# Optimization experiments

Hardware: AMD Instinct MI355X
Metric: run time of the kernel (lower is better)

## Reference

```python
import math
import jax, jax.numpy as jnp
from jax import lax
import numpy as np

D_MODEL = 2048
BATCH = 2
SEQ = 4096
DEPTH = 2

CHUNK = 64
QBLOCK = 128
N_EVEN = (DEPTH + 1) // 2
N_ODD = DEPTH // 2
EPS = 1e-6

H_A = 8
DH_A = 128
H_B = 4
DK_B = 128
DV_B = 2 * DK_B
NUM_BUCKETS = 32
MAX_DISTANCE = 128
H_C = 4
DK_C = 128
DV_C = 2 * DK_C
ROPE_BASE = 10000.0
D_D = 1024
G_D = 4
SGU_LEN = 128
D_FF = 5632
CONV_WIDTH = 3

AB_IN = 3 * H_A * DH_A + 2 * H_B * 2 * DK_B + H_B * DV_B
AB_WIDTH = H_A * DH_A + H_B * DV_B
CD_IN = 2 * H_C * DK_C + 2 * H_C * DV_C + 2 * D_D
CD_WIDTH = H_C * DV_C + D_D


def _rmsnorm(x, g):
    x32 = x.astype(jnp.float32)
    y = x32 * lax.rsqrt(jnp.mean(x32 * x32, axis=-1, keepdims=True) + EPS)
    return (y * g.astype(jnp.float32)).astype(x.dtype)


def _layernorm(x, g, b):
    x32 = x.astype(jnp.float32)
    mu = jnp.mean(x32, axis=-1, keepdims=True)
    var = jnp.mean(jnp.square(x32 - mu), axis=-1, keepdims=True)
    y = (x32 - mu) * lax.rsqrt(var + EPS)
    return (y * g.astype(jnp.float32) + b.astype(jnp.float32)).astype(x.dtype)


def _heads(t, n_heads, dh):
    b, s, _ = t.shape
    return t.reshape(b, s, n_heads, dh).transpose(0, 2, 1, 3)


def _merge_heads(t):
    b, h, s, d = t.shape
    return t.transpose(0, 2, 1, 3).reshape(b, s, h * d)


def _rel_bucket(rel):
    nb = NUM_BUCKETS // 2
    max_exact = nb // 2
    ret = jnp.where(rel > 0, nb, 0)
    n = jnp.abs(rel)
    n_f = jnp.maximum(n, 1).astype(jnp.float32)
    large = max_exact + (jnp.log(n_f / max_exact) / math.log(MAX_DISTANCE / max_exact)
                         * (nb - max_exact)).astype(jnp.int32)
    large = jnp.minimum(large, nb - 1)
    return ret + jnp.where(n < max_exact, n, large)


def _stick_breaking(q, k, v):
    b, h, s, dh = q.shape
    scale = dh ** -0.5
    kpos = jnp.arange(s)

    def block(i):
        start = i * QBLOCK
        qpos = start + jnp.arange(QBLOCK)
        q_blk = lax.dynamic_slice_in_dim(q, start, QBLOCK, axis=2)
        z = jnp.einsum('bhqd,bhkd->bhqk', q_blk, k).astype(jnp.float32) * scale
        earlier = kpos[None, :] < qpos[:, None]
        log_1m = jnp.where(earlier, jax.nn.log_sigmoid(-z), 0.0)
        after = lax.cumsum(log_1m, axis=3, reverse=True) - log_1m
        w = jnp.where(earlier, jnp.exp(jax.nn.log_sigmoid(z) + after), 0.0)
        return jnp.einsum('bhqk,bhkd->bhqd', w.astype(v.dtype), v)

    out = lax.map(block, jnp.arange(s // QBLOCK))
    return out.transpose(1, 2, 0, 3, 4).reshape(b, h, s, dh)


def _diff_attention(q1, q2, k1, k2, v, rel_bias, lam):
    b, h, s, dk = q1.shape
    dv = v.shape[-1]
    scale = dk ** -0.5
    kpos = jnp.arange(s)

    def block(i):
        start = i * QBLOCK
        qpos = start + jnp.arange(QBLOCK)
        bucket = _rel_bucket(kpos[None, :] - qpos[:, None])
        bias = jnp.transpose(rel_bias[bucket], (2, 0, 1)).astype(jnp.float32)
        allowed = (kpos[None, :] // CHUNK) <= (qpos[:, None] // CHUNK)

        def probs(qq, kk):
            q_blk = lax.dynamic_slice_in_dim(qq, start, QBLOCK, axis=2)
            logits = jnp.einsum('bhqd,bhkd->bhqk', q_blk, kk).astype(jnp.float32) * scale + bias
            return jax.nn.softmax(jnp.where(allowed, logits, -jnp.inf), axis=-1)

        a = probs(q1, k1) - lam * probs(q2, k2)
        return jnp.einsum('bhqk,bhkd->bhqd', a.astype(v.dtype), v)

    out = lax.map(block, jnp.arange(s // QBLOCK))
    return out.transpose(1, 2, 0, 3, 4).reshape(b, h, s, dv)


def _rotary(t):
    s, d = t.shape[2], t.shape[3]
    inv_freq = ROPE_BASE ** (-jnp.arange(0, d, 2, dtype=jnp.float32) / d)
    ang = jnp.arange(s, dtype=jnp.float32)[:, None] * inv_freq[None, :]
    cos = jnp.concatenate([jnp.cos(ang), jnp.cos(ang)], axis=-1)
    sin = jnp.concatenate([jnp.sin(ang), jnp.sin(ang)], axis=-1)
    t1, t2 = jnp.split(t, 2, axis=-1)
    return t * cos + jnp.concatenate([-t2, t1], axis=-1) * sin


def _retention(q, k, v):
    b, h, s, dk = q.shape
    dv = v.shape[-1]
    n = s // CHUNK
    log_g = jnp.log(1.0 - 2.0 ** (-5.0 - jnp.arange(h, dtype=jnp.float32)))
    idx = jnp.arange(CHUNK, dtype=jnp.float32)
    intra_decay = jnp.exp(log_g[:, None, None] * jnp.abs(idx[:, None] - idx[None, :]))
    q_decay = jnp.exp(log_g[:, None] * (idx + 1.0))
    k_decay = jnp.exp(log_g[:, None] * (CHUNK - 1.0 - idx))
    chunk_decay = jnp.exp(log_g * CHUNK)

    qc = q.reshape(b, h, n, CHUNK, dk)
    kc = k.reshape(b, h, n, CHUNK, dk)
    vc = v.reshape(b, h, n, CHUNK, dv)
    scores = jnp.einsum('bhncd,bhnmd->bhncm', qc, kc) * intra_decay[None, :, None]
    intra = jnp.einsum('bhncm,bhnme->bhnce', scores, vc)
    kv = jnp.einsum('bhncd,bhnce->bhnde', kc * k_decay[None, :, None, :, None], vc)

    def step(state, kv_n):
        return chunk_decay[None, :, None, None] * state + kv_n, state

    _, prev = lax.scan(step, jnp.zeros((b, h, dk, dv), jnp.float32),
                       kv.transpose(2, 0, 1, 3, 4))
    cross = jnp.einsum('bhncd,nbhde->bhnce', qc, prev) * q_decay[None, :, None, :, None]
    return (intra + cross).reshape(b, h, s, dv)


def _spatial_gate(v, w_s, b_s):
    b, s, _ = v.shape
    vg = v.reshape(b, s // SGU_LEN, SGU_LEN, G_D, D_D // G_D)
    pos = jnp.arange(SGU_LEN)
    mask = (pos[None, :] // CHUNK) <= (pos[:, None] // CHUNK)
    w = jnp.where(mask[None], w_s, 0.0)
    out = jnp.einsum('gij,bnjgc->bnigc', w, vg) + b_s.T[None, None, :, :, None]
    return out.reshape(b, s, D_D)


def _mixer_ab(h, w_in, w_out, rel_bias, lam_vecs, subln_g, lam_init):
    b, s, _ = h.shape
    p = h @ w_in
    sa = H_A * DH_A
    sbq = H_B * 2 * DK_B
    qa, ka, va, qb, kb, vb = jnp.split(
        p, np.cumsum([sa, sa, sa, sbq, sbq])[:5].tolist(), axis=-1)
    o_a = _stick_breaking(_heads(qa, H_A, DH_A), _heads(ka, H_A, DH_A), _heads(va, H_A, DH_A))
    qb = qb.reshape(b, s, H_B, 2, DK_B).transpose(0, 2, 3, 1, 4)
    kb = kb.reshape(b, s, H_B, 2, DK_B).transpose(0, 2, 3, 1, 4)
    lv = lam_vecs.astype(jnp.float32)
    lam = jnp.exp(jnp.sum(lv[0] * lv[1])) - jnp.exp(jnp.sum(lv[2] * lv[3])) + lam_init
    o_b = _diff_attention(qb[:, :, 0], qb[:, :, 1], kb[:, :, 0], kb[:, :, 1],
                          _heads(vb, H_B, DV_B), rel_bias, lam)
    o_b = _rmsnorm(o_b, subln_g) * (1.0 - lam_init)
    return jnp.concatenate([_merge_heads(o_a), _merge_heads(o_b)], axis=-1) @ w_out


def _mixer_cd(h, w_in, w_out, ret_norm_g, ln_g, ln_b, sgu_w, sgu_b):
    sq = H_C * DK_C
    sv = H_C * DV_C
    qc, kc, vc, gc, zd = jnp.split(
        h @ w_in, np.cumsum([sq, sq, sv, sv])[:4].tolist(), axis=-1)
    q = _rotary(_heads(qc, H_C, DK_C).astype(jnp.float32)) * (DK_C ** -0.5)
    k = _rotary(_heads(kc, H_C, DK_C).astype(jnp.float32))
    y = _retention(q, k, _heads(vc, H_C, DV_C).astype(jnp.float32))
    y = _rmsnorm(y, ret_norm_g).astype(h.dtype)
    o_c = jax.nn.silu(gc) * _merge_heads(y)
    u, v = jnp.split(jax.nn.gelu(zd), 2, axis=-1)
    o_d = u * _spatial_gate(_layernorm(v, ln_g, ln_b), sgu_w, sgu_b)
    return jnp.concatenate([o_c, o_d], axis=-1) @ w_out


def _conv_ffn(h, w_up, conv_w, conv_b, w_down):
    s = h.shape[1]
    up = h @ w_up
    padded = jnp.pad(up, ((0, 0), (CONV_WIDTH - 1, 0), (0, 0)))
    c = conv_b + sum(conv_w[j] * padded[:, j:j + s] for j in range(CONV_WIDTH))
    a, g = jnp.split(c, 2, axis=-1)
    return (jax.nn.silu(g) * a) @ w_down


def setup_inputs(seed: int = 0) -> dict:
    key = jax.random.key(seed)
    ks = jax.random.split(key, 20)
    nrm = jax.random.normal
    f32 = jnp.float32
    return {
        "x": nrm(ks[0], (BATCH, SEQ, D_MODEL), f32),
        "norm_mix_g": 1.0 + 0.02 * nrm(ks[1], (DEPTH, D_MODEL), f32),
        "norm_ffn_g": 1.0 + 0.02 * nrm(ks[2], (DEPTH, D_MODEL), f32),
        "final_norm_g": 1.0 + 0.02 * nrm(ks[3], (D_MODEL,), f32),
        "rel_bias": 0.2 * nrm(ks[4], (NUM_BUCKETS, H_B), f32),
        "ab_w_in": nrm(ks[5], (N_EVEN, D_MODEL, AB_IN), f32) * D_MODEL ** -0.5,
        "ab_w_out": nrm(ks[6], (N_EVEN, AB_WIDTH, D_MODEL), f32) * AB_WIDTH ** -0.5,
        "diff_lambda": 0.1 * nrm(ks[7], (N_EVEN, 4, DK_B), f32),
        "diff_subln_g": 1.0 + 0.02 * nrm(ks[8], (N_EVEN, DV_B), f32),
        "cd_w_in": nrm(ks[9], (N_ODD, D_MODEL, CD_IN), f32) * D_MODEL ** -0.5,
        "cd_w_out": nrm(ks[10], (N_ODD, CD_WIDTH, D_MODEL), f32) * CD_WIDTH ** -0.5,
        "ret_norm_g": 1.0 + 0.02 * nrm(ks[11], (N_ODD, DV_C), f32),
        "sgu_ln_g": 1.0 + 0.02 * nrm(ks[12], (N_ODD, D_D), f32),
        "sgu_ln_b": 0.02 * nrm(ks[13], (N_ODD, D_D), f32),
        "sgu_w": nrm(ks[14], (N_ODD, G_D, SGU_LEN, SGU_LEN), f32) * SGU_LEN ** -0.5,
        "sgu_b": 1.0 + 0.02 * nrm(ks[15], (N_ODD, G_D, SGU_LEN), f32),
        "ffn_w_up": nrm(ks[16], (DEPTH, D_MODEL, 2 * D_FF), f32) * D_MODEL ** -0.5,
        "ffn_conv_w": nrm(ks[17], (DEPTH, CONV_WIDTH, 2 * D_FF), f32) * CONV_WIDTH ** -0.5,
        "ffn_conv_b": 0.02 * nrm(ks[18], (DEPTH, 2 * D_FF), f32),
        "ffn_w_down": nrm(ks[19], (DEPTH, D_FF, D_MODEL), f32) * D_FF ** -0.5,
    }


def reference(x, norm_mix_g, norm_ffn_g, final_norm_g, rel_bias, ab_w_in, ab_w_out,
              diff_lambda, diff_subln_g, cd_w_in, cd_w_out, ret_norm_g, sgu_ln_g,
              sgu_ln_b, sgu_w, sgu_b, ffn_w_up, ffn_conv_w, ffn_conv_b, ffn_w_down):
    for layer in range(DEPTH):
        h = _rmsnorm(x, norm_mix_g[layer])
        j = layer // 2
        if layer % 2 == 0:
            lam_init = 0.8 - 0.6 * math.exp(-0.3 * layer)
            x = x + _mixer_ab(h, ab_w_in[j], ab_w_out[j], rel_bias, diff_lambda[j],
                              diff_subln_g[j], lam_init)
        else:
            x = x + _mixer_cd(h, cd_w_in[j], cd_w_out[j], ret_norm_g[j], sgu_ln_g[j],
                              sgu_ln_b[j], sgu_w[j], sgu_b[j])
        h = _rmsnorm(x, norm_ffn_g[layer])
        x = x + _conv_ffn(h, ffn_w_up[layer], ffn_conv_w[layer], ffn_conv_b[layer],
                          ffn_w_down[layer])
    return _rmsnorm(x, final_norm_g)
```

## Files before the change

### kernel.hip

```cpp
#include <hip/hip_runtime.h>
#include <hip/hip_bf16.h>
#include <cstdio>
#include <cstdint>

#ifndef PROBE_PHASE
#define PROBE_PHASE -1
#endif
#ifndef PROBE_SEL
#define PROBE_SEL 0
#endif
#ifndef PROBE_NPH
#define PROBE_NPH 1
#endif
#ifndef MK_PER_PHASE
#define MK_PER_PHASE 0
#endif

namespace pg8 {
#define PG8_LAS __attribute__((address_space(3)))
typedef unsigned short bf16_t;
typedef short bf16x8 __attribute__((ext_vector_type(8)));
typedef float f32x4 __attribute__((ext_vector_type(4)));
typedef unsigned u32x4 __attribute__((ext_vector_type(4)));
constexpr int BM = 256, BK = 64, HALF = 128, HTB = HALF * BK * 2, STAGE_BYTES = 8 * HTB, NXCD = 8, WGM = 8;

__host__ __device__ __forceinline__ int lds_byte(int r, int c) { const int st = (r >> 4) * 2 + (c >> 5), rr = r & 15, cc = c & 31, ob = rr * 64 + cc * 2; return st * 1024 + (ob ^ (((ob >> 9) & 1) << 5)); }
__host__ __device__ __forceinline__ void stage_rc(int b, int& R, int& C) { const int st = b / 1024, sb = b % 1024, swz = sb ^ (((sb >> 9) & 1) << 5); R = (st >> 1) * 16 + swz / 64; C = (st & 1) * 32 + (swz % 64) / 2; }
__host__ __device__ __forceinline__ int perm32(int rho) { const int n = rho >> 4, i = rho & 15; return 8 * (i >> 2) + 4 * n + (i & 3); }

struct Unit { int pm, pn; };
struct Gemm { const bf16_t* A; const bf16_t* Bt; int M, N, K; };

struct StaticOrder {
    int nM, nN, nwg, G, c;
    __host__ __device__ void init(int M, int N, int G_, int c_) { nM = M / BM; nN = N / BM; nwg = nM * nN; G = G_; c = c_; }
    __host__ __device__ bool next(int i, Unit& u) const {
        const long L = (long)i * G + c; if (L >= nwg) return false;
        int wgid = (int)L; { const int q = nwg / NXCD, r = nwg % NXCD, xcd = wgid % NXCD, off = wgid / NXCD; wgid = (xcd < r ? xcd * (q + 1) : r * (q + 1) + (xcd - r) * q) + off; }
        const int nig = WGM * nN, gid = wgid / nig, fm = gid * WGM, gsz = (nM - fm) < WGM ? (nM - fm) : WGM;
        u.pm = fm + ((wgid % nig) % gsz); u.pn = (wgid % nig) / gsz; return true;
    }
    __device__ __forceinline__ void a_ready(const Unit&) const {}
    __device__ __forceinline__ void done(const Unit&) const {}
};

__device__ __forceinline__ unsigned cvt_pk_bf16(float lo, float hi) { unsigned r; asm volatile("v_cvt_pk_bf16_f32 %0, %1, %2" : "=v"(r) : "v"(lo), "v"(hi)); return r; }

__device__ __forceinline__ float gelu_tanh_e(float x) { const float u = 0.7978845608028654f * (x + 0.044715f * x * x * x); const float t = 1.f - 2.f / (__expf(2.f * u) + 1.f); return 0.5f * x * (1.f + t); }
struct EpiBf16 {
    static constexpr bool PERM = true, AFTER_DRAIN = false;
    bf16_t* O; int ldc; const unsigned long long* ss; unsigned long long* lnsum; int ln_pn0, ln_pn1;
    __device__ __forceinline__ void operator()(const f32x4 (&acc)[2][2][4][2], const Unit& u, int wr, int wc, int fr, int fq) const {
        const int row0 = u.pm * BM + wr * 64 + fr; const int col0 = u.pn * BM + wc * 32 + 8 * fq;
        const bool do_ln = lnsum != nullptr && u.pn >= ln_pn0 && u.pn < ln_pn1;
        unsigned long long ssv[2][4];
#pragma unroll
        for (int ai = 0; ai < 2; ++ai)
#pragma unroll
            for (int m = 0; m < 4; ++m) ssv[ai][m] = ss ? __hip_atomic_load(ss + row0 + ai * HALF + m * 16, __ATOMIC_RELAXED, __HIP_MEMORY_SCOPE_AGENT) : 0ull;
#pragma unroll
        for (int ai = 0; ai < 2; ++ai)
#pragma unroll
            for (int m = 0; m < 4; ++m) { const int row = row0 + ai * HALF + m * 16; bf16_t* rowp = O + (size_t)row * ldc + col0;
                const float sc = ss ? __builtin_amdgcn_rsqf((float)ssv[ai][m] * (1.f / 16777216.f / 2048.f) + 1e-6f) : 1.f;
                float s1 = 0.f, s2 = 0.f;
#pragma unroll
                for (int bj = 0; bj < 2; ++bj) { const f32x4 v0 = acc[ai][bj][m][0] * sc, v1 = acc[ai][bj][m][1] * sc;
                    u32x4 w; w.x = cvt_pk_bf16(v0[0], v0[1]); w.y = cvt_pk_bf16(v0[2], v0[3]); w.z = cvt_pk_bf16(v1[0], v1[1]); w.w = cvt_pk_bf16(v1[2], v1[3]);
                    *(u32x4*)(rowp + bj * HALF) = w;
                    if (do_ln) {
#pragma unroll
                        for (int q = 0; q < 4; ++q) { const float a = gelu_tanh_e(v0[q]), b = gelu_tanh_e(v1[q]); s1 += a + b; s2 += a * a + b * b; } } }
                if (do_ln) { s1 += __shfl_xor(s1, 16); s1 += __shfl_xor(s1, 32); s2 += __shfl_xor(s2, 16); s2 += __shfl_xor(s2, 32);
                    if (fq == 0) { atomicAdd(lnsum + 2 * row, (unsigned long long)(long long)(s1 * 16777216.f)); atomicAdd(lnsum + 2 * row + 1, (unsigned long long)(long long)(s2 * 16777216.f)); } } }
    }
};
struct EpiRes {
    static constexpr bool PERM = true, AFTER_DRAIN = false;
    const float* basef; bf16_t* xb; int ldc; unsigned long long* ss;
    __device__ __forceinline__ void operator()(const f32x4 (&acc)[2][2][4][2], const Unit& u, int wr, int wc, int fr, int fq) const {
        const int row0 = u.pm * BM + wr * 64 + fr; const int col0 = u.pn * BM + wc * 32 + 8 * fq;
        f32x4 b0[2][4][2], b1[2][4][2];
#pragma unroll
        for (int ai = 0; ai < 2; ++ai)
#pragma unroll
            for (int m = 0; m < 4; ++m) { const size_t off = (size_t)(row0 + ai * HALF + m * 16) * ldc + col0;
#pragma unroll
                for (int bj = 0; bj < 2; ++bj) {
                    if (basef) { b0[ai][m][bj] = *(const f32x4*)(basef + off + bj * HALF); b1[ai][m][bj] = *(const f32x4*)(basef + off + bj * HALF + 4); }
                    else { const u32x4 w = *(const u32x4*)(xb + off + bj * HALF);
                        b0[ai][m][bj] = (f32x4){__builtin_bit_cast(float, w.x << 16), __builtin_bit_cast(float, w.x & 0xffff0000u), __builtin_bit_cast(float, w.y << 16), __builtin_bit_cast(float, w.y & 0xffff0000u)};
                        b1[ai][m][bj] = (f32x4){__builtin_bit_cast(float, w.z << 16), __builtin_bit_cast(float, w.z & 0xffff0000u), __builtin_bit_cast(float, w.w << 16), __builtin_bit_cast(float, w.w & 0xffff0000u)}; } } }
#pragma unroll
        for (int ai = 0; ai < 2; ++ai)
#pragma unroll
            for (int m = 0; m < 4; ++m) { const int row = row0 + ai * HALF + m * 16; const size_t off = (size_t)row * ldc + col0; float sq = 0.f;
#pragma unroll
                for (int bj = 0; bj < 2; ++bj) {
                    const f32x4 o0 = b0[ai][m][bj] + acc[ai][bj][m][0], o1 = b1[ai][m][bj] + acc[ai][bj][m][1];
                    u32x4 w; w.x = cvt_pk_bf16(o0[0], o0[1]); w.y = cvt_pk_bf16(o0[2], o0[3]); w.z = cvt_pk_bf16(o1[0], o1[1]); w.w = cvt_pk_bf16(o1[2], o1[3]);
                    *(u32x4*)(xb + off + bj * HALF) = w;
#pragma unroll
                    for (int q = 0; q < 4; ++q) { const unsigned ww = q == 0 ? w.x : q == 1 ? w.y : q == 2 ? w.z : w.w; const float lo = __builtin_bit_cast(float, ww << 16), hi = __builtin_bit_cast(float, ww & 0xffff0000u); sq += lo * lo + hi * hi; } }
                sq += __shfl_xor(sq, 16); sq += __shfl_xor(sq, 32);
                if (fq == 0) atomicAdd(ss + row, (unsigned long long)(sq * 16777216.f)); }
    }
};

struct EpiConv {
    static constexpr bool PERM = true, AFTER_DRAIN = false;
    bf16_t* act; const unsigned long long* ss; const float* cw; const float* cb; bf16_t* halo; PG8_LAS unsigned char* lds0;
    static constexpr int NFF = 5632, NFF2 = 11264;
    static constexpr int HX = STAGE_BYTES + 1024, CPAR = HX + 4096;
    __device__ __forceinline__ static int hxi(int wr, int ai, int rs, int bj, int wc, int fq) { return ((((((wr * 2 + ai) * 2 + rs) * 2 + bj) * 4 + wc) * 4 + fq) * 16); }
    __device__ __forceinline__ static u32x4 bperm4(int addr, u32x4 v) {
        u32x4 r; r.x = (unsigned)__builtin_amdgcn_ds_bpermute(addr, (int)v.x); r.y = (unsigned)__builtin_amdgcn_ds_bpermute(addr, (int)v.y);
        r.z = (unsigned)__builtin_amdgcn_ds_bpermute(addr, (int)v.z); r.w = (unsigned)__builtin_amdgcn_ds_bpermute(addr, (int)v.w); return r; }
    __device__ __forceinline__ void operator()(const f32x4 (&acc)[2][2][4][2], const Unit& u, int wr, int wc, int fr, int fq) const {
        asm volatile("" : "+v"(fr), "+v"(fq));
        typedef float f32x2 __attribute__((ext_vector_type(2)));
        const int lane = fq * 16 + fr, tid = (wr * 4 + wc) * 64 + lane;
        { PG8_LAS unsigned* cp = (PG8_LAS unsigned*)(lds0 + CPAR);
#pragma unroll
          for (int e = 0; e < 2; ++e) { const int idx = tid * 2 + e, bj = idx >> 9, j = (idx >> 7) & 3, c = idx & 127; const int gcol = bj * NFF + u.pn * 128 + c;
              const float f = (j < 3 ? cw[(size_t)j * NFF2 + gcol] : cb[gcol]) * (bj ? -1.4426950408889634f : -0.6931471805599453f);
              const unsigned b = cvt_pk_bf16(f, 0.f) & 0xffffu;
              cp[idx] = j < 3 ? ((c & 1) ? (b << 16) : b) : __builtin_bit_cast(unsigned, f); } }
        u32x4 pk[2][2][4];
        unsigned long long ssv[2][4];
#pragma unroll
        for (int ai = 0; ai < 2; ++ai)
#pragma unroll
            for (int m = 0; m < 4; ++m) ssv[ai][m] = __hip_atomic_load(ss + u.pm * BM + ai * HALF + wr * 64 + m * 16 + fr, __ATOMIC_RELAXED, __HIP_MEMORY_SCOPE_AGENT);
#pragma unroll
        for (int ai = 0; ai < 2; ++ai)
#pragma unroll
            for (int m = 0; m < 4; ++m) {
                const float sc = __builtin_amdgcn_rsqf((float)ssv[ai][m] * (1.f / 16777216.f / 2048.f) + 1e-6f);
#pragma unroll
                for (int bj = 0; bj < 2; ++bj) { const f32x4 v0 = acc[ai][bj][m][0] * sc, v1 = acc[ai][bj][m][1] * sc;
                    pk[ai][bj][m] = (u32x4){cvt_pk_bf16(v0[0], v0[1]), cvt_pk_bf16(v0[2], v0[3]), cvt_pk_bf16(v1[0], v1[1]), cvt_pk_bf16(v1[2], v1[3])}; } }
        const int pcol = u.pn * 256 + wc * 32 + 8 * fq;
        if (fr >= 14) {
#pragma unroll
            for (int ai = 0; ai < 2; ++ai)
#pragma unroll
                for (int bj = 0; bj < 2; ++bj) *(PG8_LAS u32x4*)(lds0 + HX + hxi(wr, ai, fr - 14, bj, wc, fq)) = pk[ai][bj][3];
            if (wr == 1) {
#pragma unroll
                for (int bj = 0; bj < 2; ++bj) *(u32x4*)(halo + ((size_t)u.pm * 4 + 2 + (fr - 14)) * NFF2 + pcol + bj * HALF) = pk[1][bj][3]; } }
        if (wr == 0 && fr < 2) {
#pragma unroll
            for (int bj = 0; bj < 2; ++bj) *(u32x4*)(halo + ((size_t)u.pm * 4 + fr) * NFF2 + pcol + bj * HALF) = pk[0][bj][0]; }
        asm volatile("s_waitcnt lgkmcnt(0)" ::: "memory"); __builtin_amdgcn_s_barrier(); asm volatile("" ::: "memory");
        const int i1 = ((lane & 48) | ((fr + 15) & 15)) * 4, i2 = ((lane & 48) | ((fr + 14) & 15)) * 4;
        const int ca = u.pn * 128 + wc * 32 + 8 * fq;
        typedef __bf16 bf16x2_t __attribute__((ext_vector_type(2)));
#define PG8_W(v_, q_) ((q_) == 0 ? (v_).x : (q_) == 1 ? (v_).y : (q_) == 2 ? (v_).z : (v_).w)
#define PG8_DOT2(x_, w_, c_) __builtin_amdgcn_fdot2_f32_bf16(__builtin_bit_cast(bf16x2_t, (unsigned)(x_)), __builtin_bit_cast(bf16x2_t, (unsigned)(w_)), (c_), false)
        u32x4 wt[2][3][2]; f32x4 bs[2][2];
        { const PG8_LAS unsigned* cpl = (const PG8_LAS unsigned*)(lds0 + CPAR) + wc * 32 + 8 * fq;
#pragma unroll
          for (int bj = 0; bj < 2; ++bj) {
#pragma unroll
              for (int j = 0; j < 3; ++j) { wt[bj][j][0] = *(const PG8_LAS u32x4*)(cpl + bj * 512 + j * 128); wt[bj][j][1] = *(const PG8_LAS u32x4*)(cpl + bj * 512 + j * 128 + 4); }
              bs[bj][0] = *(const PG8_LAS f32x4*)(cpl + bj * 512 + 384); bs[bj][1] = *(const PG8_LAS f32x4*)(cpl + bj * 512 + 388); } }
#pragma unroll
        for (int ai = 0; ai < 2; ++ai) {
            const bool top = (wr == 0 && ai == 0);
            u32x4 q1[2], q2[2];
            if (top) { q1[0] = (u32x4){0u, 0u, 0u, 0u}; q1[1] = q1[0]; q2[0] = q1[0]; q2[1] = q1[0]; }
            else { const int swr = wr == 1 ? 0 : 1, sai = wr == 1 ? ai : 0;
#pragma unroll
                for (int bj = 0; bj < 2; ++bj) { const u32x4 h14 = *(const PG8_LAS u32x4*)(lds0 + HX + hxi(swr, sai, 0, bj, wc, fq)), h15 = *(const PG8_LAS u32x4*)(lds0 + HX + hxi(swr, sai, 1, bj, wc, fq));
                    q1[bj] = h15; q2[bj] = fr == 0 ? h14 : h15; } }
#pragma unroll
            for (int m = 0; m < 4; ++m) {
                float cv[2][8];
#pragma unroll
                for (int bj = 0; bj < 2; ++bj) { const u32x4 cur = pk[ai][bj][m];
                    const u32x4 s1 = bperm4(i1, cur), s2 = bperm4(i2, cur);
                    const u32x4 p1 = fr == 0 ? q1[bj] : s1, p2 = fr < 2 ? q2[bj] : s2;
                    q1[bj] = s1; q2[bj] = s2;
#pragma unroll
                    for (int c = 0; c < 8; ++c) { const int q = c >> 1;
                        float y;
                        asm("v_dot2_f32_bf16 %0, %1, %2, %3" : "=v"(y) : "v"(PG8_W(p2, q)), "v"(PG8_W(wt[bj][0][c >> 2], c & 3)), "v"(bs[bj][c >> 2][c & 3]));
                        y = PG8_DOT2(PG8_W(p1, q), PG8_W(wt[bj][1][c >> 2], c & 3), y);
                        cv[bj][c] = PG8_DOT2(PG8_W(cur, q), PG8_W(wt[bj][2][c >> 2], c & 3), y); } }
// ... 911 lines not shown
    unsigned long long* const SS = (unsigned long long*)(ws + WS_SS); (void)SS; unsigned long long* const LNS = (unsigned long long*)(ws + WS_LNS); (void)LNS; bf16* const HALO = (bf16*)(ws + WS_HALO); (void)HALO; bf16* const SCR = (bf16*)(ws + WS_SCR); (void)SCR; float* const SCAL = (float*)(ws + WS_SCAL); float2* const ROPE = (float2*)(ws + WS_ROPE); \
    (void)gw; (void)NGW; (void)gt; (void)NGT; (void)x_in; (void)W_ABIN; (void)W_ABOUT; (void)W_CDIN; (void)W_CDOUT; (void)W_UP0; (void)W_UP1; (void)W_DN0; (void)W_DN1; (void)XN; (void)OB16; (void)X; (void)ACT; (void)P; (void)OBF; (void)KV; (void)PREV; (void)UP; (void)SCAL; (void)ROPE;
#define AIN(k) (ap_->in[k])

#if !MK_PER_PHASE
    for (int u = threadIdx.x; u < (LDS_BYTES - LDSCTL_OFF) / 4; u += NWAVES * 64) ((LAS unsigned*)(ldsl + LDSCTL_OFF))[u] = 0u;
    __syncthreads();
    XcdBarrier bar = xcd_barrier_post((unsigned*)(args.ws + WS_CTL) + 4096 + args.li * XCD_BAR_WORDS, (volatile LAS unsigned*)(ldsl + MISC_OFF) + 8);
#define GRID_BAR() xcd_barrier(bar)
#else
#define GRID_BAR() do {} while (0)
#endif
    const int lo = args.ph_lo, hi_ph = args.ph_hi;
#ifndef PH_MASK
#define PH_MASK 0xFFFFFFu
#endif
#define IN(k) (((PH_MASK >> (k)) & 1u) && lo <= (k) && (k) < hi_ph)
#define SEAM(k) do { if (IN(k) && IN((k) + 1)) GRID_BAR(); } while (0)
#ifndef REPEAT_MASK
#define REPEAT_MASK 0u
#endif
#define NREP(k) (((REPEAT_MASK >> (k)) & 1u) ? 2 : 1)

#define RAW_TO_XN(SRC, SSP) do { \
        for (int m = gw; m < MTOK; m += NGW) { const GAS f32x4* xr = (const GAS f32x4*)((SRC) + (size_t)m * DM) + lane; f32x4 v[8]; float s = 0.f; \
            _Pragma("unroll") for (int j = 0; j < 8; ++j) { v[j] = xr[64 * j]; s += (v[j].x * v[j].x + v[j].y * v[j].y) + (v[j].z * v[j].z + v[j].w * v[j].w); } \
            s = wave_sum(s); if (lane == 0) (SSP)[m] = (unsigned long long)(s * 16777216.f); \
            GAS v2u* o8 = (GAS v2u*)(XN + (size_t)m * DM) + lane; \
            _Pragma("unroll") for (int j = 0; j < 8; ++j) { v2u w; w.x = pk2(v[j].x, v[j].y); w.y = pk2(v[j].z, v[j].w); o8[64 * j] = w; } } } while (0)

#ifndef CT_P5
#define CT_P5 4300
#endif
    constexpr int CT_ABIN = 32 * (AB_IN / 64), CT_SQ = 32 * (DM / 64), CT_CDIN = 32 * (CD_IN / 64), CT_UP = 32 * (DFF2 / 64), CT_DN = (DFF / 64) * (DM / 64);
    constexpr int CT_L0 = CT_ABIN + CT_SQ + CT_UP + CT_DN, CT_ALL = CT_L0 + CT_CDIN + CT_SQ + CT_UP + CT_DN, CT_S1 = CT_L0 + CT_P5, CT_S2 = CT_ALL - CT_DN;
#define CONVERT_TILES(FIRST, LAST, W_ID, N_W) do { \
        LAS unsigned* T = (LAS unsigned*)(ldsl + wave * 9216); \
        const int rp = lane >> 4, cq = lane & 15; \
        struct TileRef { const float* src; bf16* dst; const float* gk; int K, N, perm; }; \
        auto tile_ref = [&](int it, TileRef& t) -> int { \
            int r = it; \
            if (r < CT_ABIN) { t = TileRef{AIN(5), W_ABIN, AIN(1), DM, AB_IN, 0}; return r; } r -= CT_ABIN; \
            if (r < CT_SQ) { t = TileRef{AIN(6), W_ABOUT, nullptr, DM, DM, 0}; return r; } r -= CT_SQ; \
            if (r < CT_UP) { t = TileRef{AIN(16), W_UP0, AIN(2), DM, DFF2, 1}; return r; } r -= CT_UP; \
            if (r < CT_DN) { t = TileRef{AIN(19), W_DN0, nullptr, DFF, DM, 0}; return r; } r -= CT_DN; \
            if (r < CT_CDIN) { t = TileRef{AIN(9), W_CDIN, AIN(1) + DM, DM, CD_IN, 0}; return r; } r -= CT_CDIN; \
            if (r < CT_SQ) { t = TileRef{AIN(10), W_CDOUT, nullptr, DM, DM, 0}; return r; } r -= CT_SQ; \
            if (r < CT_UP) { t = TileRef{AIN(16) + (size_t)DM * DFF2, W_UP1, AIN(2) + DM, DM, DFF2, 1}; return r; } r -= CT_UP; \
            t = TileRef{AIN(19) + (size_t)DFF * DM, W_DN1, nullptr, DFF, DM, 0}; return r; \
        }; \
        f32x4 va[8], vb[8]; float ga[8], gb[8]; \
        auto tile_load = [&](int it) { \
            TileRef t; const int r = tile_ref(it, t); const int nblk = t.N / 64, kb = r / nblk, nb = r % nblk; \
            const float* p = t.src + (size_t)(kb * 64 + 2 * rp) * t.N + nb * 64 + 4 * cq; \
            _Pragma("unroll") \
            for (int i = 0; i < 8; ++i) { va[i] = __builtin_nontemporal_load((const f32x4*)(p + (size_t)(8 * i) * t.N)); vb[i] = __builtin_nontemporal_load((const f32x4*)(p + (size_t)(8 * i + 1) * t.N)); \
                ga[i] = t.gk ? t.gk[kb * 64 + 8 * i + 2 * rp] : 1.f; gb[i] = t.gk ? t.gk[kb * 64 + 8 * i + 2 * rp + 1] : 1.f; } \
        }; \
        const int ct_last = (LAST), ct_step = (N_W); \
        int it = (FIRST) + (W_ID); \
        if (it < ct_last) tile_load(it); \
        while (it < ct_last) { \
            _Pragma("unroll") \
            for (int i = 0; i < 8; ++i) { \
                _Pragma("unroll") \
                for (int j = 0; j < 4; ++j) T[(4 * cq + j) * 36 + 4 * i + rp] = pk2(va[i][j] * ga[i], vb[i][j] * gb[i]); } \
            TileRef t; const int r = tile_ref(it, t); const int nblk = t.N / 64, kb = r / nblk, nb = r % nblk; \
            const int n0_ = nb * 64; const int drow0 = !t.perm ? n0_ : (n0_ < DFF ? (n0_ >> 7) * 256 + (n0_ & 127) : ((n0_ - DFF) >> 7) * 256 + 128 + ((n0_ - DFF) & 127)); \
            const int nxt = it + ct_step; \
            if (nxt < ct_last) tile_load(nxt); \
            LDS_WAIT(); asm volatile("" ::: "memory"); \
            _Pragma("unroll") \
            for (int o = 0; o < 8; ++o) { const int idx = o * 64 + lane, n = idx >> 3, c = idx & 7; \
                const v4u w = *(const LAS v4u*)(T + n * 36 + 4 * c); \
                *(GAS v4u*)(t.dst + (size_t)(drow0 + n) * t.K + kb * 64 + 8 * c) = w; } \
            LDS_WAIT(); asm volatile("" ::: "memory"); \
            it = nxt; \
        } \
    } while (0)

    for (int rep_ = 0; rep_ < NREP(0); ++rep_) if (IN(0)) { if (rep_) GRID_BAR(); PHASE_ENV();
        if (G == 256) { CONVERT_TILES(0, CT_L0, gw, NGW); } else { CONVERT_TILES(0, CT_ALL, gw, NGW); }
        for (int e = gt; e < SEQ * 64; e += NGT) { const int pos = e >> 6, i = e & 63;
            double f = 1.0; for (int k = 0; k < i; ++k) f *= 0.8659643233600653;
            const float ang = (float)pos * (float)f;
            double rev = (double)ang * 0.15915494309189535; rev -= floor(rev);
            const float rv = (float)rev;
            ROPE[e] = make_float2(__builtin_amdgcn_cosf(rv), __builtin_amdgcn_sinf(rv)); }
        if (vcu == 0 && wave == 0) { const float* lv = AIN(7);
            float a = lv[lane] * lv[128 + lane] + lv[64 + lane] * lv[192 + lane]; float b = lv[256 + lane] * lv[384 + lane] + lv[320 + lane] * lv[448 + lane];
            a = wave_sum(a); b = wave_sum(b);
            if (lane == 0) SCAL[0] = expf(a) - expf(b) + 0.2f; }
        RAW_TO_XN(x_in, SS);
    }
    SEAM(0);

    for (int rep_ = 0; rep_ < NREP(1); ++rep_) if (IN(1)) { if (rep_) GRID_BAR(); PHASE_ENV(); pg8::Gemm g{XN, W_ABIN, MTOK, AB_IN, DM}; pg8::StaticOrder S; S.init(MTOK, AB_IN, G, bx);
        pg8::EpiBf16 E{P, AB_IN, SS, nullptr, 0, 0}; pg8::gemm_phase<pg8::EpiBf16, pg8::StaticOrder, true, true>(ldsl, g, S, E, tid); }
    SEAM(1);

    for (int rep_ = 0; rep_ < NREP(2); ++rep_) if (IN(2)) { if (rep_) GRID_BAR(); PHASE_ENV();
#ifndef NO_B
        if (!(ap_->sel & 1)) { const int bh = vcu >> 5, comp = (vcu >> 4) & 1, s = vcu & 15, b = bh >> 2, h = bh & 3;
          float* tb = (float*)(lds + att::B2_TB);
          if (tid < 448) { const int rel = tid - 256 - 127, n = rel < 0 ? -rel : rel; int bucket = (n < 8) ? n : 8 + (31 - __clz((n * n) >> 6)); if (n >= 8 && bucket > 15) bucket = 15; if (rel > 0) bucket += 16;
              const float* rb = AIN(4); tb[tid] = (rel >= -127 && rel <= 63) ? (rb[bucket * 4 + h] - rb[15 * 4 + h]) * (1.f / att::SCALE) : 0.f; }
          __syncthreads();
          const bf16* Pb = P + (size_t)b * SEQ * AB_IN;
          for (int i = 0; i < 2; ++i) { const int q128 = i ? 31 - s : s;
              att::attnB2_unit<AB_IN, 1024>(Pb + (size_t)(128 * q128) * AB_IN + 3072 + h * 256 + comp * 128, Pb, 4096 + h * 256 + comp * 128, 5120 + h * 256,
                                            OBF + (size_t)comp * MTOK * 1024 + (size_t)(b * SEQ + 128 * q128) * 1024 + h * 256, q128, (char*)lds, ap_->sel); } }
#endif
#ifndef NO_A
#ifndef NREP_A
#define NREP_A 1
#endif
        for (int ra_ = 0; ra_ < NREP_A; ++ra_) if (!(ap_->sel & 2))
        { const int bh = vcu >> 4, qb = vcu & 15, b = bh >> 3, h = bh & 7;
          const bf16* Pb = P + (size_t)b * SEQ * AB_IN;
          att::attnA_unit<AB_IN, DM>(Pb + (size_t)(256 * qb) * AB_IN + h * 128, Pb, 1024 + h * 128, 2048 + h * 128, OB16 + (size_t)(b * SEQ + 256 * qb) * DM + h * 128, qb, (char*)lds); }
#endif
    }
    SEAM(2);

    for (int rep_ = 0; rep_ < NREP(3); ++rep_) if (IN(3)) { if (rep_) GRID_BAR(); PHASE_ENV();
        const float lam = SCAL[0]; const float* sg = AIN(8);
        f32x4 g4[4];
#pragma unroll
        for (int q = 0; q < 4; ++q) g4[q] = *(const f32x4*)(sg + (lane & 15) * 16 + q * 4);
        for (int row0 = gw * 2; row0 < MTOK; row0 += NGW * 2) { f32x4 a[2][4], c[2][4];
#pragma unroll
            for (int rr = 0; rr < 2; ++rr)
#pragma unroll
                for (int q = 0; q < 4; ++q) { a[rr][q] = *(const f32x4*)(OBF + (size_t)(row0 + rr) * 1024 + lane * 16 + q * 4); c[rr][q] = *(const f32x4*)(OBF + (size_t)MTOK * 1024 + (size_t)(row0 + rr) * 1024 + lane * 16 + q * 4); }
#pragma unroll
            for (int rr = 0; rr < 2; ++rr) { float ss = 0.f;
#pragma unroll
                for (int q = 0; q < 4; ++q) { a[rr][q] = a[rr][q] - lam * c[rr][q]; ss += (a[rr][q].x * a[rr][q].x + a[rr][q].y * a[rr][q].y) + (a[rr][q].z * a[rr][q].z + a[rr][q].w * a[rr][q].w); }
                ss += __shfl_xor(ss, 1); ss += __shfl_xor(ss, 2); ss += __shfl_xor(ss, 4); ss += __shfl_xor(ss, 8);
                const float rs = rsqrtf(ss * (1.f / 256.f) + EPS) * 0.8f;
                v4u w0, w1;
                w0.x = pk2(a[rr][0].x * rs * g4[0].x, a[rr][0].y * rs * g4[0].y); w0.y = pk2(a[rr][0].z * rs * g4[0].z, a[rr][0].w * rs * g4[0].w);
                w0.z = pk2(a[rr][1].x * rs * g4[1].x, a[rr][1].y * rs * g4[1].y); w0.w = pk2(a[rr][1].z * rs * g4[1].z, a[rr][1].w * rs * g4[1].w);
                w1.x = pk2(a[rr][2].x * rs * g4[2].x, a[rr][2].y * rs * g4[2].y); w1.y = pk2(a[rr][2].z * rs * g4[2].z, a[rr][2].w * rs * g4[2].w);
                w1.z = pk2(a[rr][3].x * rs * g4[3].x, a[rr][3].y * rs * g4[3].y); w1.w = pk2(a[rr][3].z * rs * g4[3].z, a[rr][3].w * rs * g4[3].w);
                bf16* op = OB16 + (size_t)(row0 + rr) * DM + 1024 + lane * 16; *(v4u*)op = w0; *(v4u*)(op + 8) = w1; } }
    }
    SEAM(3);

    for (int rep_ = 0; rep_ < NREP(4); ++rep_) if (IN(4)) { if (rep_) GRID_BAR(); PHASE_ENV(); pg8::Gemm g{OB16, W_ABOUT, MTOK, DM, DM}; pg8::StaticOrder S; S.init(MTOK, DM, G, bx);
        pg8::EpiRes E{nullptr, XN, DM, SS + 1 * MTOK}; pg8::gemm_phase<pg8::EpiRes, pg8::StaticOrder, false, true>(ldsl, g, S, E, tid); }
    SEAM(4);

#define FFN_PHASES(PB, WUP, WDN, L, SSIN, SSOUT) \
    for (int rep_ = 0; rep_ < NREP(PB); ++rep_) if (IN(PB)) { if (rep_) GRID_BAR(); PHASE_ENV(); pg8::Gemm g{XN, WUP, MTOK, DFF2, DM}; pg8::StaticOrder S; S.init(MTOK, DFF2, G, bx); \
        pg8::EpiConv E{ACT, SS + (SSIN) * MTOK, AIN(17) + (size_t)(L) * 3 * DFF2, AIN(18) + (size_t)(L) * DFF2, HALO, ldsl}; \
        pg8::gemm_phase<pg8::EpiConv, pg8::StaticOrder, true, true>(ldsl, g, S, E, tid); \
        if (G == 256 && bx >= 128) { if ((PB) == 5) { CONVERT_TILES(CT_L0, CT_S1, (bx - 128) * NWAVES + wave, 128 * NWAVES); } else { CONVERT_TILES(CT_S2, CT_ALL, (bx - 128) * NWAVES + wave, 128 * NWAVES); } } } \
    SEAM(PB); \
    for (int rep_ = 0; rep_ < NREP(PB + 1); ++rep_) if (IN(PB + 1)) { if (rep_) GRID_BAR(); PHASE_ENV(); conv_fix(HALO, ACT, AIN(17) + (size_t)(L) * 3 * DFF2, AIN(18) + (size_t)(L) * DFF2, gt, NGT); } \
    SEAM(PB + 1); \
    for (int rep_ = 0; rep_ < NREP(PB + 2); ++rep_) if (IN(PB + 2)) { if (rep_) GRID_BAR(); PHASE_ENV(); pg8::Gemm g{ACT, WDN, MTOK, DM, DFF}; pg8::StaticOrder S; S.init(MTOK, DM, G, bx); \
        if ((L) == 1 && G == 256) { pg8::EpiFinal E{XN, DM, SS + (SSOUT) * MTOK, (unsigned*)(ws + WS_CNT), AIN(3), ap_->out}; pg8::gemm_phase<pg8::EpiFinal, pg8::StaticOrder, false, true>(ldsl, g, S, E, tid); } \
        else { pg8::EpiRes E{nullptr, XN, DM, SS + (SSOUT) * MTOK}; pg8::gemm_phase<pg8::EpiRes, pg8::StaticOrder, false, true>(ldsl, g, S, E, tid); } } \
    SEAM(PB + 2);

    auto conv_fix = [&](const bf16* halo, bf16* act, const float* cw, const float* cb, int gt_, int ngt_) {
        constexpr int NCH = DFF / 8;
        for (int task = gt_; task < NCH * 64; task += ngt_) { const int ch = task % NCH, rr = (task / NCH) & 1, pm = task / (2 * NCH), n0 = ch * 8;
            const int pca = (n0 >> 7) * 256 + (n0 & 127); const bool first = (pm & 15) == 0;
            const bf16* H = halo + (size_t)pm * 4 * DFF2; const bf16* Hp = H - (size_t)4 * DFF2;
            float cv[2][8];
#pragma unroll
            for (int bj = 0; bj < 2; ++bj) { const int pc = pca + bj * 128, cc = bj * DFF + n0; const v4u z = {0u, 0u, 0u, 0u};
                const v4u c0 = *(const v4u*)(H + pc), c1 = *(const v4u*)(H + DFF2 + pc);
                const v4u q254 = first ? z : *(const v4u*)(Hp + 2 * DFF2 + pc), q255 = first ? z : *(const v4u*)(Hp + 3 * DFF2 + pc);
                const v4u x2 = rr == 0 ? q254 : q255, x1 = rr == 0 ? q255 : c0, x0 = rr == 0 ? c0 : c1;
#pragma unroll
                for (int q = 0; q < 4; ++q) {
                    cv[bj][2 * q] = cb[cc + 2 * q] + cw[cc + 2 * q] * bflo(x2[q]) + cw[DFF2 + cc + 2 * q] * bflo(x1[q]) + cw[2 * DFF2 + cc + 2 * q] * bflo(x0[q]);
                    cv[bj][2 * q + 1] = cb[cc + 2 * q + 1] + cw[cc + 2 * q + 1] * bfhi(x2[q]) + cw[DFF2 + cc + 2 * q + 1] * bfhi(x1[q]) + cw[2 * DFF2 + cc + 2 * q + 1] * bfhi(x0[q]); } }
            float o[8];
#pragma unroll
            for (int q = 0; q < 8; ++q) o[q] = silu_f(cv[1][q]) * cv[0][q];
            v4u w; w.x = pk2(o[0], o[1]); w.y = pk2(o[2], o[3]); w.z = pk2(o[4], o[5]); w.w = pk2(o[6], o[7]);
            *(v4u*)(act + (size_t)(pm * 256 + rr) * DFF + n0) = w; }
    };

    FFN_PHASES(5, W_UP0, W_DN0, 0, 1, 2)

    for (int rep_ = 0; rep_ < NREP(8); ++rep_) if (IN(8)) { if (rep_) GRID_BAR(); PHASE_ENV(); pg8::Gemm g{XN, W_CDIN, MTOK, CD_IN, DM}; pg8::StaticOrder S; S.init(MTOK, CD_IN, G, bx);
        pg8::EpiBf16 E{P, CD_IN, SS + 2 * MTOK, LNS, 16, 20}; pg8::gemm_phase<pg8::EpiBf16, pg8::StaticOrder, true, true>(ldsl, g, S, E, tid);
        if (G == 256 && bx >= 128) { CONVERT_TILES(CT_S1, CT_S2, (bx - 128) * NWAVES + wave, 128 * NWAVES); } }
    SEAM(8);

    for (int rep_ = 0; rep_ < NREP(9); ++rep_) if (IN(9)) { if (rep_) GRID_BAR(); PHASE_ENV();
        for (int u = vcu; u < 8 * 64; u += G) { const int bh = u >> 6, n = u & 63;
            att::ret_kv_unit<CD_IN>(P, ROPE, KV + ((size_t)bh * 64 + n) * 32768, bh >> 2, bh & 3, n, (char*)lds); }
        for (int u = vcu; u < 256; u += G) { const int g = u & 3, nbk = (u >> 2) & 31, b = u >> 7;
            att::sgu_unit<CD_IN, DM>(P, LNS, AIN(12), AIN(13), AIN(14) + (size_t)g * 128 * 128, AIN(15) + g * 128, OB16, (size_t)b * SEQ + 128 * nbk, g, (char*)lds); }
    }
    SEAM(9);

    for (int rep_ = 0; rep_ < NREP(10); ++rep_) if (IN(10)) { if (rep_) GRID_BAR(); PHASE_ENV();
        if (wave < 4) for (int e4 = (vcu * 4 + wave) * 64 + lane; e4 < 8 * 256 * 128 / 4; e4 += G * 4 * 64) { const int e = e4 * 4; const int bh = e >> 15, h = bh & 3; const int r = e & 32767;
            const float g64 = __expf(64.f * __logf(1.f - exp2f(-5.f - (float)h)));
            const bf16* src = KV + (size_t)bh * 64 * 32768 + r; bf16* dst = PREV + (size_t)bh * 64 * 32768 + r; float st[4] = {0.f, 0.f, 0.f, 0.f};
#pragma unroll 16
            for (int n = 0; n < 64; ++n) { const v2u kv = *(const v2u*)(src + (size_t)n * 32768);
                v2u w; w.x = pk2(st[0], st[1]); w.y = pk2(st[2], st[3]); *(v2u*)(dst + (size_t)n * 32768) = w;
                st[0] = g64 * st[0] + bflo(kv.x); st[1] = g64 * st[1] + bfhi(kv.x); st[2] = g64 * st[2] + bflo(kv.y); st[3] = g64 * st[3] + bfhi(kv.y); } }
    }
    SEAM(10);

    for (int rep_ = 0; rep_ < NREP(11); ++rep_) if (IN(11)) { if (rep_) GRID_BAR(); PHASE_ENV();
        for (int u = vcu; u < 256; u += G) { const int bh = u >> 5, np = u & 31;
            att::ret_out_unit<CD_IN, DM>(P, ROPE, PREV, AIN(11), OB16, bh >> 2, bh & 3, np, (char*)lds); }
    }
    SEAM(11);

    for (int rep_ = 0; rep_ < NREP(12); ++rep_) if (IN(12)) { if (rep_) GRID_BAR(); PHASE_ENV(); pg8::Gemm g{OB16, W_CDOUT, MTOK, DM, DM}; pg8::StaticOrder S; S.init(MTOK, DM, G, bx);
        pg8::EpiRes E{nullptr, XN, DM, SS + 3 * MTOK}; pg8::gemm_phase<pg8::EpiRes, pg8::StaticOrder, false, true>(ldsl, g, S, E, tid); }
    SEAM(12);

    FFN_PHASES(13, W_UP1, W_DN1, 1, 3, 4)

    for (int rep_ = 0; rep_ < NREP(16); ++rep_) if (IN(16) && G != 256) { if (rep_) GRID_BAR(); PHASE_ENV(); const float* fg = AIN(3); const unsigned long long* ss4 = SS + 4 * MTOK;
        for (int m0 = gw * 4; m0 < MTOK; m0 += NGW * 4) { v4u v[4][4]; float rstd[4];
#pragma unroll
            for (int rr = 0; rr < 4; ++rr) { const GAS v4u* xr = (const GAS v4u*)(XN + (size_t)(m0 + rr) * DM) + lane;
#pragma unroll
                for (int j = 0; j < 4; ++j) v[rr][j] = xr[64 * j];
                rstd[rr] = rsqrtf((float)ss4[m0 + rr] * (1.f / 16777216.f / DM) + EPS); }
#pragma unroll
            for (int rr = 0; rr < 4; ++rr) { float* orow = ap_->out + (size_t)(m0 + rr) * DM;
#pragma unroll
                for (int j = 0; j < 4; ++j) { const int c0 = (64 * j + lane) * 8; const f32x4 g0 = *(const f32x4*)(fg + c0), g1 = *(const f32x4*)(fg + c0 + 4); const float r_ = rstd[rr];
                    const f32x4 o0 = {bflo(v[rr][j].x) * r_ * g0.x, bfhi(v[rr][j].x) * r_ * g0.y, bflo(v[rr][j].y) * r_ * g0.z, bfhi(v[rr][j].y) * r_ * g0.w};
                    const f32x4 o1 = {bflo(v[rr][j].z) * r_ * g1.x, bfhi(v[rr][j].z) * r_ * g1.y, bflo(v[rr][j].w) * r_ * g1.z, bfhi(v[rr][j].w) * r_ * g1.w};
                    *(GAS f32x4*)(orow + c0) = o0; *(GAS f32x4*)(orow + c0 + 4) = o1; } } }
    }
#undef IN
#undef SEAM
}

extern "C" void kernel_launch(void* const* d_in, const int* in_sizes, int n_in, void* d_out, int out_size, void* d_ws, size_t ws_size, hipStream_t stream) {
    static int grid = 0;
    if (grid == 0) {
        if (n_in != 20 || in_sizes[0] != MTOK * DM || out_size != MTOK * DM || ws_size < WS_END) {
            fprintf(stderr, "kernel_launch: unexpected shapes: n_in %d in0 %d out %d ws %zu (need >= %zu)\n", n_in, n_in > 0 ? in_sizes[0] : -1, out_size, ws_size, (size_t)WS_END); grid = -1; return; }
        int dev = 0, cus = 0;
        if (hipGetDevice(&dev) != hipSuccess || hipDeviceGetAttribute(&cus, hipDeviceAttributeMultiprocessorCount, dev) != hipSuccess) { grid = -1; return; }
        if (hipFuncSetAttribute((const void*)mega_fwd, hipFuncAttributeMaxDynamicSharedMemorySize, LDS_BYTES) != hipSuccess) { fprintf(stderr, "kernel_launch: hipFuncSetAttribute failed\n"); grid = -1; return; }
        int per_cu = 0;
        if (hipOccupancyMaxActiveBlocksPerMultiprocessor(&per_cu, (const void*)mega_fwd, NWAVES * 64, LDS_BYTES) != hipSuccess || per_cu < 1) { fprintf(stderr, "kernel_launch: occupancy query says %d blocks per CU\n", per_cu); }
        (void)hipGetLastError();
        grid = cus;
    }
    if (grid < 0) return;
    hipMemsetAsync((char*)d_ws + WS_CTL, 0, CTL_ZERO_BYTES, stream);
    Args a{};
    for (int i = 0; i < 20; ++i) a.in[i] = (const float*)d_in[i];
    a.out = (float*)d_out; a.ws = (unsigned char*)d_ws;
#if MK_PER_PHASE
    for (int p = 0; p < N_PHASES; ++p) { a.ph_lo = p; a.ph_hi = p + 1; hipLaunchKernelGGL(mega_fwd, dim3(grid), dim3(NWAVES * 64), LDS_BYTES, stream, a); }
#else
    a.ph_lo = 0; a.ph_hi = (grid == 256) ? N_PHASES - 1 : N_PHASES; hipLaunchKernelGGL         (mega_fwd, dim3(grid), dim3(NWAVES * 64), LDS_BYTES, stream, a);
#if PROBE_PHASE >= 0
    a.ph_lo = PROBE_PHASE; a.ph_hi = PROBE_PHASE + PROBE_NPH; a.sel = PROBE_SEL; a.li = 1; hipLaunchKernelGGL(mega_fwd, dim3(grid), dim3(NWAVES * 64), LDS_BYTES, stream, a);
#endif
#endif
    const hipError_t le = hipPeekAtLastError();
    if (le != hipSuccess) fprintf(stderr, "kernel_launch: launch failed: %s\n", hipGetErrorName(le));
}
```

Before: 1.795 ms.

## Fold conv halo fix into down-projection GEMM to drop a grid barrier

Removes the separate conv_fix phase and its grid barrier between the FFN up-projection and down-projection. Each workgroup now repairs the two halo rows of the M-panels it will consume in the down GEMM just before starting it, reusing the same static tile order. Each task now computes both halo rows per channel chunk, and the conv weights are loaded as vectors. The cost is that workgroups sharing a panel may redo the fix redundantly, and correctness depends on every workgroup fixing all panels it reads before any reader uses them.

```diff
diff --git a/kernel.hip b/kernel.hip
--- a/kernel.hip
+++ b/kernel.hip
@@ -34,7 +34,7 @@
 struct StaticOrder {
     int nM, nN, nwg, G, c;
     __host__ __device__ void init(int M, int N, int G_, int c_) { nM = M / BM; nN = N / BM; nwg = nM * nN; G = G_; c = c_; }
-    __host__ __device__ bool next(int i, Unit& u) const {
+    __host__ __device__ __attribute__((always_inline)) bool next(int i, Unit& u) const {
         const long L = (long)i * G + c; if (L >= nwg) return false;
         int wgid = (int)L; { const int q = nwg / NXCD, r = nwg % NXCD, xcd = wgid % NXCD, off = wgid / NXCD; wgid = (xcd < r ? xcd * (q + 1) : r * (q + 1) + (xcd - r) * q) + off; }
         const int nig = WGM * nN, gid = wgid / nig, fm = gid * WGM, gsz = (nM - fm) < WGM ? (nM - fm) : WGM;
@@ -1252,15 +1252,28 @@
         pg8::EpiRes E{nullptr, XN, DM, SS + 1 * MTOK}; pg8::gemm_phase<pg8::EpiRes, pg8::StaticOrder, false, true>(ldsl, g, S, E, tid); }
     SEAM(4);
 
+#ifndef FIX_IN_DOWN
+#define FIX_IN_DOWN 1
+#endif
+#if FIX_IN_DOWN
+#define FIX_PHASE(PB, L) if (IN(PB) && !IN(PB + 1) && IN(PB + 2)) GRID_BAR();
+#define FIX_LOCAL(L) { pg8::Unit fu; for (int fi = 0; S.next(fi, fu); ++fi) conv_fix_panel(HALO, ACT, AIN(17) + (size_t)(L) * 3 * DFF2, AIN(18) + (size_t)(L) * DFF2, fu.pm, tid); \
+          asm volatile("s_waitcnt vmcnt(0)" ::: "memory"); __syncthreads(); }
+#else
+#define FIX_PHASE(PB, L) \
+    for (int rep_ = 0; rep_ < NREP(PB + 1); ++rep_) if (IN(PB + 1)) { if (rep_) GRID_BAR(); PHASE_ENV(); conv_fix(HALO, ACT, AIN(17) + (size_t)(L) * 3 * DFF2, AIN(18) + (size_t)(L) * DFF2, gt, NGT); } \
+    SEAM(PB + 1);
+#define FIX_LOCAL(L)
+#endif
 #define FFN_PHASES(PB, WUP, WDN, L, SSIN, SSOUT) \
     for (int rep_ = 0; rep_ < NREP(PB); ++rep_) if (IN(PB)) { if (rep_) GRID_BAR(); PHASE_ENV(); pg8::Gemm g{XN, WUP, MTOK, DFF2, DM}; pg8::StaticOrder S; S.init(MTOK, DFF2, G, bx); \
         pg8::EpiConv E{ACT, SS + (SSIN) * MTOK, AIN(17) + (size_t)(L) * 3 * DFF2, AIN(18) + (size_t)(L) * DFF2, HALO, ldsl}; \
         pg8::gemm_phase<pg8::EpiConv, pg8::StaticOrder, true, true>(ldsl, g, S, E, tid); \
         if (G == 256 && bx >= 128) { if ((PB) == 5) { CONVERT_TILES(CT_L0, CT_S1, (bx - 128) * NWAVES + wave, 128 * NWAVES); } else { CONVERT_TILES(CT_S2, CT_ALL, (bx - 128) * NWAVES + wave, 128 * NWAVES); } } } \
     SEAM(PB); \
-    for (int rep_ = 0; rep_ < NREP(PB + 1); ++rep_) if (IN(PB + 1)) { if (rep_) GRID_BAR(); PHASE_ENV(); conv_fix(HALO, ACT, AIN(17) + (size_t)(L) * 3 * DFF2, AIN(18) + (size_t)(L) * DFF2, gt, NGT); } \
-    SEAM(PB + 1); \
+    FIX_PHASE(PB, L) \
     for (int rep_ = 0; rep_ < NREP(PB + 2); ++rep_) if (IN(PB + 2)) { if (rep_) GRID_BAR(); PHASE_ENV(); pg8::Gemm g{ACT, WDN, MTOK, DM, DFF}; pg8::StaticOrder S; S.init(MTOK, DM, G, bx); \
+        FIX_LOCAL(L) \
         if ((L) == 1 && G == 256) { pg8::EpiFinal E{XN, DM, SS + (SSOUT) * MTOK, (unsigned*)(ws + WS_CNT), AIN(3), ap_->out}; pg8::gemm_phase<pg8::EpiFinal, pg8::StaticOrder, false, true>(ldsl, g, S, E, tid); } \
         else { pg8::EpiRes E{nullptr, XN, DM, SS + (SSOUT) * MTOK}; pg8::gemm_phase<pg8::EpiRes, pg8::StaticOrder, false, true>(ldsl, g, S, E, tid); } } \
     SEAM(PB + 2);
@@ -1285,6 +1298,34 @@
             for (int q = 0; q < 8; ++q) o[q] = silu_f(cv[1][q]) * cv[0][q];
             v4u w; w.x = pk2(o[0], o[1]); w.y = pk2(o[2], o[3]); w.z = pk2(o[4], o[5]); w.w = pk2(o[6], o[7]);
             *(v4u*)(act + (size_t)(pm * 256 + rr) * DFF + n0) = w; }
+    };
+
+    auto conv_fix_panel = [&](const bf16* halo, bf16* act, const float* cw, const float* cb, int pm, int t_) __attribute__((always_inline)) {
+        constexpr int NCH = DFF / 8; const bool first = (pm & 15) == 0;
+        const bf16* H = halo + (size_t)pm * 4 * DFF2; const bf16* Hp = H - (size_t)4 * DFF2;
+        for (int ch = t_; ch < NCH; ch += NWAVES * 64) { const int n0 = ch * 8, pca = (n0 >> 7) * 256 + (n0 & 127);
+            float cv[2][2][8];
+#pragma unroll
+            for (int bj = 0; bj < 2; ++bj) { const int pc = pca + bj * 128, cc = bj * DFF + n0; const v4u z = {0u, 0u, 0u, 0u};
+                const v4u c0 = *(const v4u*)(H + pc), c1 = *(const v4u*)(H + DFF2 + pc);
+                const v4u q254 = first ? z : *(const v4u*)(Hp + 2 * DFF2 + pc), q255 = first ? z : *(const v4u*)(Hp + 3 * DFF2 + pc);
+                float w0[8], w1[8], w2[8], bb[8];
+#pragma unroll
+                for (int hf = 0; hf < 2; ++hf) { const f32x4 a0 = *(const f32x4*)(cw + cc + 4 * hf), a1 = *(const f32x4*)(cw + DFF2 + cc + 4 * hf), a2 = *(const f32x4*)(cw + 2 * DFF2 + cc + 4 * hf), a3 = *(const f32x4*)(cb + cc + 4 * hf);
+                    w0[4 * hf] = a0.x; w0[4 * hf + 1] = a0.y; w0[4 * hf + 2] = a0.z; w0[4 * hf + 3] = a0.w; w1[4 * hf] = a1.x; w1[4 * hf + 1] = a1.y; w1[4 * hf + 2] = a1.z; w1[4 * hf + 3] = a1.w;
+                    w2[4 * hf] = a2.x; w2[4 * hf + 1] = a2.y; w2[4 * hf + 2] = a2.z; w2[4 * hf + 3] = a2.w; bb[4 * hf] = a3.x; bb[4 * hf + 1] = a3.y; bb[4 * hf + 2] = a3.z; bb[4 * hf + 3] = a3.w; }
+#pragma unroll
+                for (int q = 0; q < 4; ++q) { const int e0 = 2 * q, e1 = 2 * q + 1;
+                    cv[0][bj][e0] = bb[e0] + w0[e0] * bflo(q254[q]) + w1[e0] * bflo(q255[q]) + w2[e0] * bflo(c0[q]);
+                    cv[0][bj][e1] = bb[e1] + w0[e1] * bfhi(q254[q]) + w1[e1] * bfhi(q255[q]) + w2[e1] * bfhi(c0[q]);
+                    cv[1][bj][e0] = bb[e0] + w0[e0] * bflo(q255[q]) + w1[e0] * bflo(c0[q]) + w2[e0] * bflo(c1[q]);
+                    cv[1][bj][e1] = bb[e1] + w0[e1] * bfhi(q255[q]) + w1[e1] * bfhi(c0[q]) + w2[e1] * bfhi(c1[q]); } }
+#pragma unroll
+            for (int rr = 0; rr < 2; ++rr) { float o[8];
+#pragma unroll
+                for (int q = 0; q < 8; ++q) o[q] = silu_f(cv[rr][1][q]) * cv[rr][0][q];
+                v4u w; w.x = pk2(o[0], o[1]); w.y = pk2(o[2], o[3]); w.z = pk2(o[4], o[5]); w.w = pk2(o[6], o[7]);
+                *(v4u*)(act + (size_t)(pm * 256 + rr) * DFF + n0) = w; } }
     };
 
     FFN_PHASES(5, W_UP0, W_DN0, 0, 1, 2)
```

After: 1.776 ms. No clear change (-1.1%).
